# Kernel tuning notes

Hardware: AMD Instinct MI355X
Metric: run time of the kernel (lower is better)

## Reference

```python
import jax
import jax.numpy as jnp
from jax import lax

D_MODEL = 2048
BATCH = 16
SEQ = 256
DEPTH = 2
DEC_BATCH = 8
DEC_SEQ = 1024
PAST_LEN = 512

GRID_W = 64
N_BRANCH = 4
BRANCH_W = D_MODEL // N_BRANCH
NA_HEAD_DIM = 64
NA_HEADS = BRANCH_W // NA_HEAD_DIM
NA_WIN_ROWS = 8
NA_WIN_COLS = 16
RPB_ROWS = 2 * NA_WIN_ROWS - 1
RPB_COLS = 2 * NA_WIN_COLS - 1
ROPE_BASE = 10000.0
ATTN_BLOCK = 128
GMLP_CHUNK = 128
GMLP_GROUPS = 4
GMLP_GROUP_CH = BRANCH_W // GMLP_GROUPS
FNET_GROUPS = 4
FNET_GROUP_CH = BRANCH_W // FNET_GROUPS
POOL_WINDOWS = (2, 4, 8, 16)
POOL_GROUP_CH = BRANCH_W // len(POOL_WINDOWS)
MIX_WIDTH = N_BRANCH * BRANCH_W
D_FF = 4 * D_MODEL
EPS = 1e-6
NEG_INF = -1e30
IN_COLS = 7 * BRANCH_W + N_BRANCH * D_MODEL
SPLIT_POINTS = tuple(BRANCH_W * i for i in range(1, 8))


def rmsnorm(x, g):
    xf = x.astype(jnp.float32)
    y = xf * lax.rsqrt(jnp.mean(xf * xf, axis=-1, keepdims=True) + EPS)
    return (y * g.astype(jnp.float32)).astype(x.dtype)


def axial_angles(n):
    t = jnp.arange(n)
    pos = jnp.stack([t // GRID_W, t % GRID_W], axis=-1).astype(jnp.float32)
    half = NA_HEAD_DIM // 2
    inv = 1.0 / (ROPE_BASE ** (jnp.arange(0, half, 2, dtype=jnp.float32) / half))
    return pos[:, :, None] * inv


def apply_axial_rope(x, ang):
    B, N, H, Dh = x.shape
    xs = x.astype(jnp.float32).reshape(B, N, H, 2, 2, Dh // 4)
    cos = jnp.cos(ang)[None, :, None]
    sin = jnp.sin(ang)[None, :, None]
    x1 = xs[..., 0, :]
    x2 = xs[..., 1, :]
    out = jnp.stack([x1 * cos - x2 * sin, x1 * sin + x2 * cos], axis=-2)
    return out.reshape(x.shape).astype(x.dtype)


def context_attention(q, k, v):
    B, S, H, Dh = q.shape
    nb = S // ATTN_BLOCK
    scale = Dh ** -0.5
    kt = k.transpose(0, 2, 1, 3)
    vt = v.transpose(0, 2, 1, 3)
    qb = q.reshape(B, nb, ATTN_BLOCK, H, Dh).transpose(1, 0, 2, 3, 4)

    def block(qi):
        s = jnp.einsum('bqhd,bhkd->bhqk', qi, kt).astype(jnp.float32) * scale
        p = jax.nn.softmax(s, axis=-1).astype(vt.dtype)
        return jnp.einsum('bhqk,bhkd->bqhd', p, vt)

    o = lax.map(block, qb)
    return o.transpose(1, 0, 2, 3, 4).reshape(B, S, H * Dh), kt, vt


def latent_neighbourhood_attention(q, k, v, k_ctx, v_ctx, rpb):
    B, N, H, Dh = q.shape
    rows = N // GRID_W
    wr = min(NA_WIN_ROWS, rows)
    scale = Dh ** -0.5
    ang = axial_angles(N)
    qr = apply_axial_rope(q, ang).reshape(B, rows, GRID_W, H, Dh)
    kr = apply_axial_rope(k, ang).reshape(B, rows, GRID_W, H, Dh)
    qp = q.reshape(B, rows, GRID_W, H, Dh)
    vg = v.reshape(B, rows, GRID_W, H, Dh)
    cq = jnp.arange(GRID_W)
    cs = jnp.clip(cq - NA_WIN_COLS // 2, 0, GRID_W - NA_WIN_COLS)
    kc = jnp.arange(GRID_W)
    col_ok = (kc[None, :] >= cs[:, None]) & (kc[None, :] < cs[:, None] + NA_WIN_COLS)
    col_mask = jnp.where(col_ok, 0.0, NEG_INF).astype(jnp.float32)
    dc_idx = jnp.clip(kc[None, :] - cq[:, None], -(NA_WIN_COLS - 1), NA_WIN_COLS - 1) + NA_WIN_COLS - 1
    rpb_c = rpb[:, :, dc_idx]

    def row_block(r):
        rs = jnp.clip(r - NA_WIN_ROWS // 2, 0, rows - wr)
        q_r = lax.dynamic_index_in_dim(qr, r, axis=1, keepdims=False)
        qp_r = lax.dynamic_index_in_dim(qp, r, axis=1, keepdims=False)
        k_b = lax.dynamic_slice_in_dim(kr, rs, wr, axis=1)
        v_b = lax.dynamic_slice_in_dim(vg, rs, wr, axis=1)
        dr_idx = rs + jnp.arange(wr) - r + NA_WIN_ROWS - 1
        bias = jnp.take(rpb_c, dr_idx, axis=1).transpose(0, 2, 1, 3).astype(jnp.float32)
        bias = bias + col_mask[None, :, None, :]
        s_loc = jnp.einsum('bqhd,bwkhd->bhqwk', q_r, k_b).astype(jnp.float32) * scale + bias[None]
        s_ctx = jnp.einsum('bqhd,bhld->bhql', qp_r, k_ctx).astype(jnp.float32) * scale
        s = jnp.concatenate([s_loc.reshape(B, H, GRID_W, wr * GRID_W), s_ctx], axis=-1)
        p = jax.nn.softmax(s, axis=-1).astype(v.dtype)
        p_loc = p[..., :wr * GRID_W].reshape(B, H, GRID_W, wr, GRID_W)
        p_ctx = p[..., wr * GRID_W:]
        return (jnp.einsum('bhqwk,bwkhd->bqhd', p_loc, v_b)
                + jnp.einsum('bhql,bhld->bqhd', p_ctx, v_ctx))

    o = lax.map(row_block, jnp.arange(rows))
    return o.transpose(1, 0, 2, 3, 4).reshape(B, N, H * Dh)


def spatial_gating(u, vg, norm_g, w_s, b_s):
    B, N, _ = u.shape
    u = jax.nn.gelu(u)
    vg = rmsnorm(jax.nn.gelu(vg), norm_g)
    vc = vg.reshape(B, N // GMLP_CHUNK, GMLP_CHUNK, GMLP_GROUPS, GMLP_GROUP_CH)
    mixed = jnp.einsum('gpq,bnqgc->bnpgc', w_s, vc) + b_s.T[None, None, :, :, None]
    return u * mixed.reshape(B, N, BRANCH_W)


def fourier_mix(xf):
    B, N, _ = xf.shape
    z = xf.astype(jnp.float32).reshape(B, N, FNET_GROUPS, FNET_GROUP_CH)
    y = jnp.fft.fft2(z, axes=(1, 3), norm='ortho').real
    return y.reshape(B, N, BRANCH_W).astype(xf.dtype)


def multiscale_pool(xp, w_pool, pool_scale):
    B, N, _ = xp.shape
    xf = xp.astype(jnp.float32).reshape(B, N, len(POOL_WINDOWS), POOL_GROUP_CH)
    csum = jnp.concatenate([jnp.zeros_like(xf[:, :1]), jnp.cumsum(xf, axis=1)], axis=1)
    t = jnp.arange(N)
    means = []
    for gi, w in enumerate(POOL_WINDOWS):
        lo = jnp.clip(t - w // 2, 0, N - 1)
        hi = jnp.clip(t + w // 2 - 1, 0, N - 1)
        cg = csum[:, :, gi]
        s = jnp.take(cg, hi + 1, axis=1) - jnp.take(cg, lo, axis=1)
        means.append(s / (hi - lo + 1).astype(jnp.float32)[None, :, None])
    pooled = (jnp.stack(means, axis=2) - xf).astype(xp.dtype)
    y = jnp.einsum('bngc,gcd->bngd', pooled, w_pool).reshape(B, N, BRANCH_W)
    return y * pool_scale


def token_mixers(h, ctx_kv, w_in, b_gate, q_norm_g, k_norm_g, rpb, gmlp_norm_g,
                 w_spatial, b_spatial, w_pool, pool_scale, w_branch, w_out):
    B, N, _ = h.shape
    q, k, v, u, vg, xf, xp, gl = jnp.split(h @ w_in, SPLIT_POINTS, axis=-1)
    q = rmsnorm(q.reshape(B, N, NA_HEADS, NA_HEAD_DIM), q_norm_g)
    k = rmsnorm(k.reshape(B, N, NA_HEADS, NA_HEAD_DIM), k_norm_g)
    v = v.reshape(B, N, NA_HEADS, NA_HEAD_DIM)
    if ctx_kv is None:
        a, kt, vt = context_attention(q, k, v)
        kv = (kt, vt)
    else:
        a = latent_neighbourhood_attention(q, k, v, ctx_kv[0], ctx_kv[1], rpb)
        kv = None
    branches = (a,
                spatial_gating(u, vg, gmlp_norm_g, w_spatial, b_spatial),
                fourier_mix(xf),
                multiscale_pool(xp, w_pool, pool_scale))
    gates = jax.nn.sigmoid(gl + b_gate).reshape(B, N, N_BRANCH, D_MODEL)
    merged = gates[:, :, 0] * (branches[0] @ w_branch[0:BRANCH_W])
    for i in range(1, N_BRANCH):
        merged = merged + gates[:, :, i] * (branches[i] @ w_branch[i * BRANCH_W:(i + 1) * BRANCH_W])
    return merged @ w_out, kv


def trunk_layer(x, cond, ctx_kv, norm1_g, w_in, b_gate, q_norm_g, k_norm_g, rpb, gmlp_norm_g,
                w_spatial, b_spatial, w_pool, pool_scale, w_branch, w_out, norm2_g,
                w_mlp1, w_mlp2, w_ada, b_ada):
    m = jax.nn.silu(cond) @ w_ada + b_ada
    sh1, sc1, g1, sh2, sc2, g2 = [t[:, None, :] for t in jnp.split(m, 6, axis=-1)]
    h = rmsnorm(x, norm1_g) * (1 + sc1) + sh1
    mix, kv = token_mixers(h, ctx_kv, w_in, b_gate, q_norm_g, k_norm_g, rpb, gmlp_norm_g,
                           w_spatial, b_spatial, w_pool, pool_scale, w_branch, w_out)
    x = x + g1 * mix
    h2 = rmsnorm(x, norm2_g) * (1 + sc2) + sh2
    x = x + g2 * (jnp.square(jax.nn.relu(h2 @ w_mlp1)) @ w_mlp2)
    return x, kv


def setup_inputs(seed: int = 0) -> dict:
    key = jax.random.key(seed)
    ks = jax.random.split(key, 24)
    f32 = jnp.float32
    nrm = lambda k, shape, s: jax.random.normal(k, shape, f32) * s
    kv_shape = (DEC_BATCH, DEPTH, NA_HEADS, PAST_LEN, NA_HEAD_DIM)
    return {
        'x_prompt': nrm(ks[0], (BATCH, SEQ, D_MODEL), 1.0),
        'x_sample': nrm(ks[1], (DEC_BATCH, DEC_SEQ, D_MODEL), 1.0),
        'cache_k': nrm(ks[2], kv_shape, 1.0),
        'cache_v': nrm(ks[3], kv_shape, 1.0),
        'c': nrm(ks[4], (DEC_BATCH, D_MODEL), 1.0),
        'c_ctx': nrm(ks[5], (D_MODEL,), 1.0),
        'norm1_g': 1.0 + nrm(ks[6], (DEPTH, D_MODEL), 0.02),
        'w_in': nrm(ks[7], (DEPTH, D_MODEL, IN_COLS), D_MODEL ** -0.5),
        'b_gate': nrm(ks[8], (DEPTH, N_BRANCH * D_MODEL), 0.02),
        'q_norm_g': 1.0 + nrm(ks[9], (DEPTH, NA_HEAD_DIM), 0.02),
        'k_norm_g': 1.0 + nrm(ks[10], (DEPTH, NA_HEAD_DIM), 0.02),
        'rpb': nrm(ks[11], (DEPTH, NA_HEADS, RPB_ROWS, RPB_COLS), 0.1),
        'gmlp_norm_g': 1.0 + nrm(ks[12], (DEPTH, BRANCH_W), 0.02),
        'w_spatial': nrm(ks[13], (DEPTH, GMLP_GROUPS, GMLP_CHUNK, GMLP_CHUNK), GMLP_CHUNK ** -0.5),
        'b_spatial': 1.0 + nrm(ks[14], (DEPTH, GMLP_GROUPS, GMLP_CHUNK), 0.02),
        'w_pool': nrm(ks[15], (DEPTH, len(POOL_WINDOWS), POOL_GROUP_CH, POOL_GROUP_CH), POOL_GROUP_CH ** -0.5),
        'pool_scale': 1.0 + nrm(ks[16], (DEPTH, BRANCH_W), 0.02),
        'w_branch': nrm(ks[17], (DEPTH, MIX_WIDTH, D_MODEL), BRANCH_W ** -0.5),
        'w_out': nrm(ks[18], (DEPTH, D_MODEL, D_MODEL), D_MODEL ** -0.5),
        'norm2_g': 1.0 + nrm(ks[19], (DEPTH, D_MODEL), 0.02),
        'w_mlp1': nrm(ks[20], (DEPTH, D_MODEL, D_FF), D_MODEL ** -0.5),
        'w_mlp2': nrm(ks[21], (DEPTH, D_FF, D_MODEL), D_FF ** -0.5),
        'w_ada': nrm(ks[22], (DEPTH, D_MODEL, 6 * D_MODEL), D_MODEL ** -0.5),
        'b_ada': nrm(ks[23], (DEPTH, 6 * D_MODEL), 0.02),
    }


def reference(x_prompt, x_sample, cache_k, cache_v, c, c_ctx, norm1_g, w_in, b_gate,
              q_norm_g, k_norm_g, rpb, gmlp_norm_g, w_spatial, b_spatial, w_pool, pool_scale,
              w_branch, w_out, norm2_g, w_mlp1, w_mlp2, w_ada, b_ada):
    layer_weights = (norm1_g, w_in, b_gate, q_norm_g, k_norm_g, rpb, gmlp_norm_g, w_spatial,
                     b_spatial, w_pool, pool_scale, w_branch, w_out, norm2_g, w_mlp1, w_mlp2,
                     w_ada, b_ada)
    yp = x_prompt
    new_k = []
    new_v = []
    for l in range(DEPTH):
        yp, (k_l, v_l) = trunk_layer(yp, c_ctx[None, :], None, *[w[l] for w in layer_weights])
        new_k.append(k_l)
        new_v.append(v_l)
    ys = x_sample
    for l in range(DEPTH):
        ys, _ = trunk_layer(ys, c, (cache_k[:, l], cache_v[:, l]), *[w[l] for w in layer_weights])
    new_cache_k = jnp.stack(new_k, axis=1)
    new_cache_v = jnp.stack(new_v, axis=1)
    return (yp, ys, new_cache_k, new_cache_v)
```

## Files before the change

### kernel.hip

```cpp
#include <hip/hip_runtime.h>
#include <hip/hip_cooperative_groups.h>
#include <cstdio>
#include <cstdint>
namespace cg = cooperative_groups;


#ifndef N_LAUNCH_MODE
#define N_LAUNCH_MODE 1
#endif

#define LAS __attribute__((address_space(3)))
typedef unsigned short bf16_t;
typedef short bf16x8 __attribute__((ext_vector_type(8)));
typedef float f32x4 __attribute__((ext_vector_type(4)));
typedef float f32x2 __attribute__((ext_vector_type(2)));
typedef unsigned u32x4 __attribute__((ext_vector_type(4)));
typedef unsigned u32x2 __attribute__((ext_vector_type(2)));

constexpr int DM = 2048, NTOK = 12288, NCTXT = 4096, DFF = 8192, INC = 11776;
constexpr int NCOND = 9;
constexpr size_t MiB = 1u << 20;
constexpr size_t O_CTL = 0, O_WINT = 1 * MiB, O_WBT = 97 * MiB, O_WOT = 113 * MiB, O_W1T = 129 * MiB, O_W2T = 193 * MiB,
                 O_WFN = 257 * MiB, O_WBD = 261 * MiB, O_BDP = 265 * MiB, O_CS = 266 * MiB, O_DFT256 = 267 * MiB, O_DFT1024 = 268 * MiB,
                 O_WSB = 272 * MiB, O_MODP = 273 * MiB, O_MOD = 287 * MiB, O_CK = 288 * MiB, O_VTC = 296 * MiB, O_H = 304 * MiB,
                 O_ZM = 352 * MiB, O_ZG = 448 * MiB, O_QP = 640 * MiB, O_QR = 652 * MiB, O_KB = 660 * MiB, O_VT = 672 * MiB,
                 O_VNT = 684 * MiB, O_TT = 696 * MiB, O_BR = 720 * MiB, WS_NEED = 768 * MiB;
constexpr size_t OUTK = (size_t)NTOK * DM, OUTV = OUTK + (size_t)16 * 2 * 8 * 256 * 64;
constexpr int LDS_BYTES = 147456;
constexpr int NPHASE = 2 + 9 * 2;

struct Args { const float* in[24]; float* out; unsigned char* ws; int ph_lo, ph_hi; };
enum { I_XP = 0, I_XS, I_CK, I_CV, I_C, I_CCTX, I_N1G, I_WIN, I_BGATE, I_QNG, I_KNG, I_RPB, I_GNG, I_WSP, I_BSP, I_WPOOL, I_PSC, I_WBR, I_WOUT, I_N2G, I_W1, I_W2, I_WADA, I_BADA };

typedef __bf16 bf16x2_t __attribute__((ext_vector_type(2)));
__device__ __forceinline__ unsigned cvt_pk_bf16(float lo, float hi) { const f32x2 v = {lo, hi}; const bf16x2_t b = __builtin_convertvector(v, bf16x2_t); return __builtin_bit_cast(unsigned, b); }
__device__ __forceinline__ float bf2f(unsigned short u) { return __uint_as_float(((unsigned)u) << 16); }
__device__ __forceinline__ float bflo(unsigned u) { return __uint_as_float(u << 16); }
__device__ __forceinline__ float bfhi(unsigned u) { return __uint_as_float(u & 0xffff0000u); }
__device__ __forceinline__ bf16_t f2bf(float f) { return (bf16_t)(cvt_pk_bf16(f, 0.f) & 0xffffu); }
__device__ __forceinline__ float wave_sum(float v) {
#pragma unroll
    for (int o = 1; o < 64; o <<= 1) v += __shfl_xor(v, o);
    return v;
}
__device__ __forceinline__ float fast_exp(float x) { return __builtin_amdgcn_exp2f(x * 1.44269504089f); }
__device__ __forceinline__ float sigmoidf_(float x) { return __builtin_amdgcn_rcpf(1.0f + fast_exp(-x)); }
__device__ __forceinline__ float gelu_tanh(float x) { const float u = 0.7978845608f * (x + 0.044715f * x * x * x); return x * sigmoidf_(2.0f * u); }
#define LDS_WAIT() asm volatile("s_waitcnt lgkmcnt(0)" ::: "memory")
#define VM_WAIT() asm volatile("s_waitcnt vmcnt(0)" ::: "memory")

namespace pg8 {
constexpr int BM = 256, BK = 64, HALF = 128, HTB = HALF * BK * 2, STAGE_BYTES = 8 * HTB;
__device__ __forceinline__ int lds_byte(int r, int c) { const int st = (r >> 4) * 2 + (c >> 5), rr = r & 15, cc = c & 31, ob = rr * 64 + cc * 2; return st * 1024 + (ob ^ (((ob >> 9) & 1) << 5)); }
__device__ __forceinline__ void stage_rc(int b, int& R, int& C) { const int st = b / 1024, sb = b % 1024, swz = sb ^ (((sb >> 9) & 1) << 5); R = (st >> 1) * 16 + swz / 64; C = (st & 1) * 32 + (swz % 64) / 2; }
__device__ __forceinline__ int perm32(int rho) { const int n = rho >> 4, i = rho & 15; return 8 * (i >> 2) + 4 * n + (i & 3); }

struct Unit { const char* A; const char* B; int orow0, orow1, ocol, aux; };
__device__ __forceinline__ void tile_map(int L, int nM, int nN, int& pm, int& pn) {
    const int nwg = nM * nN; int wgid = L;
    { const int q = nwg / 8, r = nwg % 8, xcd = wgid % 8, off = wgid / 8; wgid = (xcd < r ? xcd * (q + 1) : r * (q + 1) + (xcd - r) * q) + off; }
    const int nig = 8 * nN, gid = wgid / nig, fm = gid * 8, gsz = (nM - fm) < 8 ? (nM - fm) : 8;
    pm = fm + ((wgid % nig) % gsz); pn = (wgid % nig) / gsz;
}
template <class Epi, class Sched>
__device__ __forceinline__ void gemm_phase(LAS unsigned char* lds, const int lda, const int ldb, const int K, const Sched& S, const Epi& E) {
    int tid = threadIdx.x; asm volatile("" : "+v"(tid));
    const int wid = __builtin_amdgcn_readfirstlane(tid >> 6), lane = tid & 63, wr = wid >> 2, wc = wid & 3, fr = lane & 15, fq = lane >> 4;
    const int nt = K / BK;
    unsigned voffA[2], voffB[2];
#pragma unroll
    for (int i = 0; i < 2; ++i) { int R, C; stage_rc(tid * 16 + i * 8192, R, C); const int Rb = (R & ~31) + perm32(R & 31);
        voffA[i] = (unsigned)(R * lda + C) * 2u; voffB[i] = (unsigned)(Rb * ldb + C) * 2u; }
    const size_t kstep = (size_t)(BK * 2);
    const size_t hstepA = (size_t)HALF * lda * 2, hstepB = (size_t)HALF * ldb * 2;
    const unsigned ldsw = (unsigned)wid * 1024u;
    const int aoff = lds_byte(wr * 64 + fr, fq * 8), boff = lds_byte(wc * 32 + fr, fq * 8);
#define PG8_SA(b, h) (((b) * 2 + (h)) * HTB)
#define PG8_SB(b, h) ((4 + (b) * 2 + (h)) * HTB)
#define PG8_STAGE(bufoff, gbase, voff) do { _Pragma("unroll") for (int _i = 0; _i < 2; ++_i) \
        __builtin_amdgcn_global_load_lds((const unsigned*)((const char*)(gbase) + (voff)[_i]), (LAS unsigned*)(lds + (bufoff) + ldsw + _i * 8192), 16, 0, 0); } while (0)
#define PG8_LDA(dst, b, h) do { _Pragma("unroll") for (int m = 0; m < 4; ++m) _Pragma("unroll") for (int k = 0; k < 2; ++k) dst[m][k] = *(const LAS bf16x8*)(lds + PG8_SA(b, h) + aoff + m * 2048 + k * 1024); } while (0)
#define PG8_LDB(dst, b, h) do { _Pragma("unroll") for (int n = 0; n < 2; ++n) _Pragma("unroll") for (int k = 0; k < 2; ++k) dst[n][k] = *(const LAS bf16x8*)(lds + PG8_SB(b, h) + boff + n * 2048 + k * 1024); } while (0)
#define PG8_MMA(ai, bj, At, Bt) do { __builtin_amdgcn_s_setprio(1); _Pragma("unroll") for (int m = 0; m < 4; ++m) _Pragma("unroll") for (int n = 0; n < 2; ++n) _Pragma("unroll") for (int k = 0; k < 2; ++k) \
        acc[ai][bj][m][n] = __builtin_amdgcn_mfma_f32_16x16x32_bf16(Bt[n][k], At[m][k], acc[ai][bj][m][n], 0, 0, 0); __builtin_amdgcn_s_setprio(0); } while (0)
#define PG8_WAIT_V(n) asm volatile("s_waitcnt vmcnt(" #n ")" ::: "memory")
#define PG8_WAIT_L(n) asm volatile("s_waitcnt lgkmcnt(" #n ")" ::: "memory")
#define PG8_BAR __builtin_amdgcn_s_barrier()
#define PG8_SCHED __builtin_amdgcn_sched_barrier(0)
    Unit cur, nxt; int ui = 0;
    if (!S.next(0, cur)) return;
    f32x4 acc[2][2][4][2];
#pragma unroll
    for (int a = 0; a < 2; ++a)
#pragma unroll
        for (int b = 0; b < 2; ++b)
#pragma unroll
            for (int m = 0; m < 4; ++m)
#pragma unroll
                for (int n = 0; n < 2; ++n) acc[a][b][m][n] = (f32x4){0.f, 0.f, 0.f, 0.f};
    bf16x8 At[4][2], B0[2][2], B1[2][2];
    const char* cA = cur.A; const char* cB = cur.B;
    PG8_STAGE(PG8_SB(0, 0), cB, voffB); PG8_STAGE(PG8_SB(0, 1), cB + hstepB, voffB); PG8_STAGE(PG8_SA(0, 0), cA, voffA); PG8_STAGE(PG8_SA(0, 1), cA + hstepA, voffA);
    if (wr == 1) PG8_BAR;
    PG8_WAIT_V(2); PG8_BAR;
    PG8_STAGE(PG8_SB(1, 0), cB + kstep, voffB); PG8_STAGE(PG8_SA(1, 0), cA + kstep, voffA); PG8_STAGE(PG8_SB(1, 1), cB + hstepB + kstep, voffB);
    PG8_WAIT_V(6); PG8_BAR;
    for (;;) {
        const bool has_next = S.next(ui + 1, nxt);
        const char* nA = has_next ? nxt.A : cA; const char* nB = has_next ? nxt.B : cB;
        for (int t = 0; t < nt; t += 2) {
            const bool last = (t == nt - 2);
            const char* a1 = cA + (size_t)(t + 1) * kstep;
            const char* a2 = last ? nA : cA + (size_t)(t + 2) * kstep; const char* b2 = last ? nB : cB + (size_t)(t + 2) * kstep;
            const char* a3 = a2 + kstep; const char* b3 = b2 + kstep;
            PG8_LDB(B0, 0, 0); PG8_LDB(B1, 0, 1); PG8_SCHED; PG8_LDA(At, 0, 0); PG8_STAGE(PG8_SA(1, 1), a1 + hstepA, voffA);
            PG8_WAIT_V(8); PG8_WAIT_L(0); PG8_BAR; PG8_MMA(0, 0, At, B0); PG8_MMA(0, 1, At, B1); PG8_BAR; PG8_SCHED;
            PG8_LDA(At, 0, 1); PG8_STAGE(PG8_SB(0, 0), b2, voffB); PG8_STAGE(PG8_SB(0, 1), b2 + hstepB, voffB); PG8_STAGE(PG8_SA(0, 0), a2, voffA);
            PG8_WAIT_V(8); PG8_WAIT_L(0); PG8_BAR; PG8_MMA(1, 0, At, B0); PG8_MMA(1, 1, At, B1); PG8_BAR; PG8_SCHED;
            PG8_LDB(B0, 1, 0); PG8_LDB(B1, 1, 1); PG8_SCHED; PG8_LDA(At, 1, 0); PG8_STAGE(PG8_SA(0, 1), a2 + hstepA, voffA);
            PG8_WAIT_V(8); PG8_WAIT_L(0); PG8_BAR; PG8_MMA(0, 0, At, B0); PG8_MMA(0, 1, At, B1); PG8_BAR; PG8_SCHED;
            PG8_LDA(At, 1, 1); PG8_STAGE(PG8_SB(1, 0), b3, voffB); PG8_STAGE(PG8_SB(1, 1), b3 + hstepB, voffB); PG8_STAGE(PG8_SA(1, 0), a3, voffA);
            PG8_WAIT_V(8); PG8_WAIT_L(0); PG8_BAR; PG8_MMA(1, 0, At, B0); PG8_MMA(1, 1, At, B1); PG8_BAR; PG8_SCHED;
            if constexpr (Epi::MID) { if (((t + 2) & 7) == 0 && t + 2 < nt) E.mid(acc, cur, (t + 2) >> 3, wr, wc, fr, fq); }
        }
        if (wr == 0) PG8_BAR;
        E(acc, cur, wr, wc, fr, fq);
        if (!has_next) break;
#pragma unroll
        for (int a = 0; a < 2; ++a)
#pragma unroll
            for (int b = 0; b < 2; ++b)
#pragma unroll
                for (int m = 0; m < 4; ++m)
#pragma unroll
                    for (int n = 0; n < 2; ++n) acc[a][b][m][n] = (f32x4){0.f, 0.f, 0.f, 0.f};
        cur = nxt; cA = nA; cB = nB; ++ui;
        if (wr == 1) PG8_BAR;
    }
    PG8_WAIT_V(0);
    PG8_BAR;
#undef PG8_SA
#undef PG8_SB
#undef PG8_STAGE
#undef PG8_LDA
#undef PG8_LDB
#undef PG8_MMA
#undef PG8_WAIT_V
#undef PG8_WAIT_L
#undef PG8_BAR
#undef PG8_SCHED
}

struct SchedMN {
    const char* A; const char* B; int lda, ldb, nM, nN, G, c, ocol_off, lim, split, L0, nsplit, khalf_bytes;
    __device__ __forceinline__ bool next(int i, Unit& u) const {
        int L, kh = 0, aux = 0;
        if (!split) { L = i * G + c; if (c < 0 || L >= lim) return false; }
        else { if (i > 0 || c >= 2 * nsplit) return false; const int j = c >> 1; kh = c & 1; L = L0 + j; aux = (j << 2) | 2 | kh; }
        int pm, pn; tile_map(L, nM, nN, pm, pn);
        u.A = A + (size_t)pm * 256 * lda * 2 + (size_t)kh * khalf_bytes; u.B = B + (size_t)pn * 256 * ldb * 2 + (size_t)kh * khalf_bytes;
        u.orow0 = pm * 256; u.orow1 = pm * 256 + 128; u.ocol = pn * 256 + ocol_off; u.aux = aux; return true;
    }
};
struct SchedBR {
    const char* A; const char* B; int G, c;
    __device__ __forceinline__ bool next(int i, Unit& u) const {
#ifdef EXP_B3
        const int L = i * G + c; if (L >= 48 * 8) return false;
        const int b = 3; int pm, pn; tile_map(L, 48, 8, pm, pn);
#else
        const int L = (i >> 2) * G + c; if (L >= 48 * 8) return false;
        const int b = i & 3; int pm, pn; tile_map(L, 48, 8, pm, pn);
#endif
        u.A = A + (size_t)pm * 256 * 2048 * 2 + b * 1024; u.B = B + (size_t)pn * 256 * 2048 * 2 + b * 1024; u.orow0 = pm * 256; u.orow1 = pm * 256 + 128; u.ocol = pn * 256; u.aux = b; return true;
    }
};
struct SchedFold {
    const char* A0; const char* B0; int mode, c;
    __device__ __forceinline__ bool next(int i, Unit& u) const {
        if (i > 0 || c < 0) return false;
        if (mode == 0) { if (c >= 64) return false; const int l = c >> 5, g = (c >> 3) & 3, pn = c & 7;
            u.A = A0; u.B = B0 + ((size_t)(l * 4 + g) * 2048 + pn * 256) * 128 * 2; u.orow0 = l * 12288 + 2560 + g * 128; u.orow1 = l * 12288 + 3072 + g * 128; u.ocol = pn * 256; u.aux = g; }
        else { if (c >= 32) return false; const int l = c >> 4, pm = (c & 15) >> 1, pn = c & 1;
            u.A = A0 + ((size_t)l * 2048 + pm * 256) * 512 * 2; u.B = B0 + ((size_t)l * 512 + pn * 256) * 512 * 2; u.orow0 = l * 2048 + pm * 256; u.orow1 = u.orow0 + 128; u.ocol = 1536 + pn * 256; u.aux = 0; }
        return true;
    }
};
struct SchedDFT {
    const char* Amat; const char* TT; int latent, c;
    __device__ __forceinline__ bool next(int i, Unit& u) const {
        if (i > 0 || c < 0) return false;
        if (latent) { if (c >= 64) return false; const int bb = c >> 3, pm = (c & 7) >> 1, pn = c & 1;
            u.A = Amat + (size_t)pm * 256 * 2048 * 2; u.B = TT + ((size_t)bb * 512 + pn * 256) * 2048 * 2; u.orow0 = NCTXT + bb * 1024 + pm * 256; u.orow1 = u.orow0 + 128; u.ocol = 1024 + pn * 256; }
        else { if (c >= 32) return false; const int bb = c >> 1, pn = c & 1;
            u.A = Amat; u.B = TT + ((size_t)bb * 512 + pn * 256) * 512 * 2; u.orow0 = bb * 256; u.orow1 = u.orow0 + 128; u.ocol = 1024 + pn * 256; }
        u.aux = 0; return true;
    }
};

__device__ __forceinline__ u32x4 pack8(const f32x4 v0, const f32x4 v1) { u32x4 w; w.x = cvt_pk_bf16(v0[0], v0[1]); w.y = cvt_pk_bf16(v0[2], v0[3]); w.z = cvt_pk_bf16(v1[0], v1[1]); w.w = cvt_pk_bf16(v1[2], v1[3]); return w; }
struct EpiStore {
    static constexpr bool MID = false;
    bf16_t* O; int ldc;
    __device__ __forceinline__ void operator()(const f32x4 (&acc)[2][2][4][2], const Unit& u, int wr, int wc, int fr, int fq) const {
        asm volatile("" : "+v"(fr), "+v"(fq));
#pragma unroll
        for (int ai = 0; ai < 2; ++ai)
#pragma unroll
            for (int m = 0; m < 4; ++m) { bf16_t* rowp = O + (size_t)((ai ? u.orow1 : u.orow0) + wr * 64 + m * 16 + fr) * ldc + u.ocol + wc * 32 + 8 * fq;
#pragma unroll
                for (int bj = 0; bj < 2; ++bj) *(u32x4*)(rowp + bj * 128) = pack8(acc[ai][bj][m][0], acc[ai][bj][m][1]); }
    }
};
struct EpiZ {
    static constexpr bool MID = false;
    bf16_t* Zm; bf16_t* Zg; const float* bgate;
    __device__ __forceinline__ void operator()(const f32x4 (&acc)[2][2][4][2], const Unit& u, int wr, int wc, int fr, int fq) const {
        asm volatile("" : "+v"(fr), "+v"(fq));
        const int pn = u.ocol >> 8; const int cb = wc * 32 + 8 * fq;
        if (pn >= 16) {
            const int col0 = u.ocol - 4096 + cb;
            f32x4 bv[2][2];
#pragma unroll
            for (int bj = 0; bj < 2; ++bj)
#pragma unroll
                for (int n = 0; n < 2; ++n) bv[bj][n] = *(const f32x4*)(bgate + col0 + bj * 128 + 4 * n);
#pragma unroll
            for (int ai = 0; ai < 2; ++ai)
#pragma unroll
                for (int m = 0; m < 4; ++m) { bf16_t* rowp = Zg + (size_t)((ai ? u.orow1 : u.orow0) + wr * 64 + m * 16 + fr) * 8192 + col0;
#pragma unroll
                    for (int bj = 0; bj < 2; ++bj) { f32x4 v0 = acc[ai][bj][m][0] + bv[bj][0], v1 = acc[ai][bj][m][1] + bv[bj][1];
#pragma unroll
                        for (int e = 0; e < 4; ++e) { v0[e] = sigmoidf_(v0[e]); v1[e] = sigmoidf_(v1[e]); }
                        *(u32x4*)(rowp + bj * 128) = pack8(v0, v1); } }
        } else {
            const bool gel = (pn >= 6 && pn < 10);
#pragma unroll
            for (int ai = 0; ai < 2; ++ai)
#pragma unroll
                for (int m = 0; m < 4; ++m) { bf16_t* rowp = Zm + (size_t)((ai ? u.orow1 : u.orow0) + wr * 64 + m * 16 + fr) * 4096 + u.ocol + cb;
#pragma unroll
                    for (int bj = 0; bj < 2; ++bj) { f32x4 v0 = acc[ai][bj][m][0], v1 = acc[ai][bj][m][1];
                        if (gel) {
#pragma unroll
                            for (int e = 0; e < 4; ++e) { v0[e] = gelu_tanh(v0[e]); v1[e] = gelu_tanh(v1[e]); } }
                        *(u32x4*)(rowp + bj * 128) = pack8(v0, v1); } }
        }
    }
};
struct EpiHid {
    static constexpr bool MID = false;
    bf16_t* O;
    __device__ __forceinline__ void operator()(const f32x4 (&acc)[2][2][4][2], const Unit& u, int wr, int wc, int fr, int fq) const {
        asm volatile("" : "+v"(fr), "+v"(fq));
#pragma unroll
        for (int ai = 0; ai < 2; ++ai)
#pragma unroll
            for (int m = 0; m < 4; ++m) { bf16_t* rowp = O + (size_t)((ai ? u.orow1 : u.orow0) + wr * 64 + m * 16 + fr) * DFF + u.ocol + wc * 32 + 8 * fq;
#pragma unroll
                for (int bj = 0; bj < 2; ++bj) { f32x4 v0 = acc[ai][bj][m][0], v1 = acc[ai][bj][m][1];
#pragma unroll
                    for (int e = 0; e < 4; ++e) { const float a = fmaxf(v0[e], 0.f), b = fmaxf(v1[e], 0.f); v0[e] = a * a; v1[e] = b * b; }
                    *(u32x4*)(rowp + bj * 128) = pack8(v0, v1); } }
    }
};
__device__ __forceinline__ void ho_send(const f32x4 (&acc)[2][2][4][2], unsigned long long* sb, unsigned* flag, int tidp) {
#pragma unroll
    for (int ai = 0; ai < 2; ++ai)
#pragma unroll
        for (int m = 0; m < 4; ++m)
#pragma unroll
            for (int bj = 0; bj < 2; ++bj)
#pragma unroll
                for (int n = 0; n < 2; ++n) { const f32x4 v = acc[ai][bj][m][n]; unsigned long long* p = sb + (size_t)((((ai * 4 + m) * 2 + bj) * 2 + n) * 1024);
                    __hip_atomic_store(p, ((unsigned long long)__float_as_uint(v[1]) << 32) | __float_as_uint(v[0]), __ATOMIC_RELAXED, __HIP_MEMORY_SCOPE_AGENT);
                    __hip_atomic_store(p + 1, ((unsigned long long)__float_as_uint(v[3]) << 32) | __float_as_uint(v[2]), __ATOMIC_RELAXED, __HIP_MEMORY_SCOPE_AGENT); }
    asm volatile("s_waitcnt vmcnt(0)" ::: "memory");
    __syncthreads();
    if (tidp == 0) __hip_atomic_store(flag, 1u, __ATOMIC_RELEASE, __HIP_MEMORY_SCOPE_AGENT);
}
__device__ __forceinline__ void ho_wait(unsigned* flag, int tidp) {
    if (tidp == 0) { unsigned spin = 0; while (__hip_atomic_load(flag, __ATOMIC_ACQUIRE, __HIP_MEMORY_SCOPE_AGENT) == 0u) { __builtin_amdgcn_s_sleep(2); if (++spin > (1u << 24)) break; } }
    __syncthreads();
}
__device__ __forceinline__ f32x4 ho_get(unsigned long long* sb, int ai, int m, int bj, int n) {
    unsigned long long* p = sb + (size_t)((((ai * 4 + m) * 2 + bj) * 2 + n) * 1024);
    const unsigned long long a0 = __hip_atomic_load(p, __ATOMIC_RELAXED, __HIP_MEMORY_SCOPE_AGENT), a1 = __hip_atomic_load(p + 1, __ATOMIC_RELAXED, __HIP_MEMORY_SCOPE_AGENT);
    return (f32x4){__uint_as_float((unsigned)a0), __uint_as_float((unsigned)(a0 >> 32)), __uint_as_float((unsigned)a1), __uint_as_float((unsigned)(a1 >> 32))};
}
struct EpiRes {
    static constexpr bool MID = false;
    const float* xp; const float* xs; float* out; const float* mod; int gsel;
    float* S; unsigned* flags;
    __device__ __forceinline__ void operator()(const f32x4 (&acc)[2][2][4][2], const Unit& u, int wr, int wc, int fr, int fq) const {
        asm volatile("" : "+v"(fr), "+v"(fq));
        const int sp = u.aux & 2, jt = u.aux >> 2;
        const int tidp = (wr * 4 + wc) * 64 + fq * 16 + fr;
        unsigned long long* sb = (unsigned long long*)(S + (size_t)jt * 65536) + (size_t)tidp * 2;
        if (sp && (u.aux & 1)) { ho_send(acc, sb, flags + jt * 16, tidp); return; }
        if (sp) ho_wait(flags + jt * 16, tidp);
        const int pm = u.orow0 >> 8; const int cond = pm < 16 ? 0 : 1 + ((pm - 16) >> 2);
        const int col0 = u.ocol + wc * 32 + 8 * fq;
        const float* gp = mod + ((size_t)cond * 6 + gsel) * 2048 + col0;
        f32x4 gv[2][2];
#pragma unroll
        for (int bj = 0; bj < 2; ++bj)
#pragma unroll
            for (int n = 0; n < 2; ++n) gv[bj][n] = *(const f32x4*)(gp + bj * 128 + 4 * n);
        const float* src = pm < 16 ? xp : xs - (size_t)NCTXT * DM;
#pragma unroll
        for (int ai = 0; ai < 2; ++ai)
#pragma unroll
            for (int m = 0; m < 4; ++m) { const size_t off = (size_t)((ai ? u.orow1 : u.orow0) + wr * 64 + m * 16 + fr) * DM + col0;
#pragma unroll
                for (int bj = 0; bj < 2; ++bj)
#pragma unroll
                    for (int n = 0; n < 2; ++n) { const f32x4 xv = *(const f32x4*)(src + off + bj * 128 + 4 * n);
                        f32x4 v = acc[ai][bj][m][n];
                        if (sp) v += ho_get(sb, ai, m, bj, n);
                        *(f32x4*)(out + off + bj * 128 + 4 * n) = xv + gv[bj][n] * v; }
                if (m & 1) asm volatile("" ::: "memory"); }
    }
};
struct EpiBR {
    static constexpr bool MID = true;
    const bf16_t* Zg; bf16_t* merged; float* S; unsigned* flags;
    __device__ __forceinline__ void scale(f32x4 (&acc)[2][2][4][2], const Unit& u, int b, bool ratio, int wr, int wc, int fr, int fq) const {
        const int col0 = u.ocol + wc * 32 + 8 * fq;
#pragma unroll
        for (int ai = 0; ai < 2; ++ai) {
            u32x4 gw[4][2], nw[4][2];
#pragma unroll
            for (int m = 0; m < 4; ++m)
#pragma unroll
                for (int bj = 0; bj < 2; ++bj) { const bf16_t* gp = Zg + (size_t)((ai ? u.orow1 : u.orow0) + wr * 64 + m * 16 + fr) * 8192 + b * 2048 + col0 + bj * 128;
                    gw[m][bj] = *(const u32x4*)gp; if (ratio) nw[m][bj] = *(const u32x4*)(gp + 2048); }
#pragma unroll
            for (int m = 0; m < 4; ++m)
#pragma unroll
                for (int bj = 0; bj < 2; ++bj) { const u32x4 g4 = gw[m][bj];
                    float g[8] = {bflo(g4.x), bfhi(g4.x), bflo(g4.y), bfhi(g4.y), bflo(g4.z), bfhi(g4.z), bflo(g4.w), bfhi(g4.w)};
#pragma unroll
                    for (int e = 0; e < 8; ++e) g[e] = fmaxf(g[e], 1e-6f);
                    if (ratio) { const u32x4 n4 = nw[m][bj];
                        const float gn[8] = {bflo(n4.x), bfhi(n4.x), bflo(n4.y), bfhi(n4.y), bflo(n4.z), bfhi(n4.z), bflo(n4.w), bfhi(n4.w)};
#pragma unroll
                        for (int e = 0; e < 8; ++e) g[e] *= __builtin_amdgcn_rcpf(fmaxf(gn[e], 1e-6f)); }
                    f32x4 v0 = acc[ai][bj][m][0], v1 = acc[ai][bj][m][1];
                    v0[0] *= g[0]; v0[1] *= g[1]; v0[2] *= g[2]; v0[3] *= g[3]; v1[0] *= g[4]; v1[1] *= g[5]; v1[2] *= g[6]; v1[3] *= g[7];
                    acc[ai][bj][m][0] = v0; acc[ai][bj][m][1] = v1; }
            asm volatile("" ::: "memory"); }
    }
    __device__ __forceinline__ void mid(f32x4 (&acc)[2][2][4][2], const Unit& u, int seg, int wr, int wc, int fr, int fq) const {
        asm volatile("" : "+v"(fr), "+v"(fq));
        const int base = (u.aux & 2) ? (u.aux & 1) * 2 : 0;
        scale(acc, u, base + seg - 1, true, wr, wc, fr, fq);
    }
    __device__ __forceinline__ void operator()(f32x4 (&acc)[2][2][4][2], const Unit& u, int wr, int wc, int fr, int fq) const {
        asm volatile("" : "+v"(fr), "+v"(fq));
        const int sp = u.aux & 2, kh = u.aux & 1, jt = u.aux >> 2;
        const int tidp = (wr * 4 + wc) * 64 + fq * 16 + fr;
        unsigned long long* sb = (unsigned long long*)(S + (size_t)jt * 65536) + (size_t)tidp * 2;
        scale(acc, u, sp ? kh * 2 + 1 : 3, false, wr, wc, fr, fq);
        if (sp && kh) { ho_send(acc, sb, flags + jt * 16, tidp); return; }
        if (sp) ho_wait(flags + jt * 16, tidp);
        const int col0 = u.ocol + wc * 32 + 8 * fq;
#pragma unroll
        for (int ai = 0; ai < 2; ++ai)
#pragma unroll
            for (int m = 0; m < 4; ++m) { const size_t row = (size_t)((ai ? u.orow1 : u.orow0) + wr * 64 + m * 16 + fr);
#pragma unroll
                for (int bj = 0; bj < 2; ++bj) { f32x4 v0 = acc[ai][bj][m][0], v1 = acc[ai][bj][m][1];
                    if (sp) { v0 += ho_get(sb, ai, m, bj, 0); v1 += ho_get(sb, ai, m, bj, 1); }
                    *(u32x4*)(merged + row * DM + col0 + bj * 128) = pack8(v0, v1); }
                asm volatile("" ::: "memory"); }
    }
};
}

__device__ __forceinline__ void transpose_item(const float* W, int N, int k0, int n0, bf16_t* D, int ldo, int dn0, int dk0, LAS float* scr, int lane) {
#pragma unroll 8
    for (int i = 0; i < 32; ++i) { const int kk = 2 * i + (lane >> 5); scr[kk * 33 + (lane & 31)] = W[(size_t)(k0 + kk) * N + n0 + (lane & 31)]; }
    LDS_WAIT(); asm volatile("" ::: "memory");
    const int c = lane & 7;
#pragma unroll
    for (int j = 0; j < 4; ++j) { const int n = (lane >> 3) + 8 * j; const LAS float* s = scr + (8 * c) * 33 + n;
        u32x4 o; o.x = cvt_pk_bf16(s[0 * 33], s[1 * 33]); o.y = cvt_pk_bf16(s[2 * 33], s[3 * 33]); o.z = cvt_pk_bf16(s[4 * 33], s[5 * 33]); o.w = cvt_pk_bf16(s[6 * 33], s[7 * 33]);
        *(u32x4*)(D + (size_t)(dn0 + n) * ldo + dk0 + 8 * c) = o; }
    LDS_WAIT(); asm volatile("" ::: "memory");
}

__device__ __forceinline__ void phase_p0(const Args& a, LAS unsigned char* lds, int tid, int lane, int wave, int G, int bid) {
    unsigned char* ws = a.ws;
    LAS float* scr = (LAS float*)(lds + wave * 16384);
    const int gw = bid * 8 + wave, NGW = G * 8;
    if (bid == 0 && tid < 16) ((unsigned*)(ws + O_CTL))[64 * tid] = 0u;
    if (bid == 0 && tid < 32) ((unsigned*)(ws + O_CTL))[1024 + 64 * tid] = 0u;
    constexpr int IT_WIN = 32 * 368, IT_WBR = 32 * 64, IT_WOUT = 32 * 64, IT_W1 = 32 * 256, IT_W2 = 128 * 64, IT_L = IT_WIN + IT_WBR + IT_WOUT + IT_W1 + IT_W2;
    constexpr int IT_CV = 128 * 16;
    for (int it = gw; it < 2 * IT_L + IT_CV; it += NGW) {
        if (it >= 2 * IT_L) {
            const int r = it - 2 * IT_L, mtx = r >> 4, kb = (r >> 1) & 7, nb = r & 1;
            transpose_item(a.in[I_CV] + (size_t)mtx * 512 * 64, 64, kb * 64, nb * 32, (bf16_t*)(ws + O_VTC) + (size_t)mtx * 64 * 512, 512, nb * 32, kb * 64, scr, lane);
            continue;
        }
        const int l = it / IT_L; int r = it % IT_L;
        if (r < IT_WIN) {
            const int kb = r / 368, nb = r % 368, k0 = kb * 64, n0 = nb * 32;
            const float* W = a.in[I_WIN] + (size_t)l * DM * INC;
            if (n0 >= 2560 && n0 < 3072) {
                const int g = (n0 - 2560) >> 7, c0 = (n0 - 2560) & 127;
                bf16_t* D = (bf16_t*)(ws + O_WFN) + ((size_t)(l * 4 + g) * 2048) * 128;
#pragma unroll 8
                for (int i = 0; i < 32; ++i) { const int kk = 2 * i + (lane >> 5); D[(size_t)(k0 + kk) * 128 + c0 + (lane & 31)] = f2bf(W[(size_t)(k0 + kk) * INC + n0 + (lane & 31)]); }
            } else {
                const int dn0 = n0 < 2560 ? n0 : n0 + 512;
                transpose_item(W, INC, k0, n0, (bf16_t*)(ws + O_WINT) + (size_t)l * 12288 * 2048, 2048, dn0, k0, scr, lane);
            }
            continue;
        } r -= IT_WIN;
        if (r < IT_WBR) {
            const int kb = r / 64, nb = r % 64, k0 = kb * 64, n0 = nb * 32;
            const float* W = a.in[I_WBR] + (size_t)l * DM * DM;
            if (k0 < 1536) transpose_item(W, DM, k0, n0, (bf16_t*)(ws + O_WBT) + (size_t)l * DM * DM, 2048, n0, k0, scr, lane);
            else transpose_item(W, DM, k0, n0, (bf16_t*)(ws + O_WBD) + (size_t)l * DM * 512, 512, n0, k0 - 1536, scr, lane);
            continue;
        } r -= IT_WBR;
        if (r < IT_WOUT) { const int kb = r / 64, nb = r % 64; transpose_item(a.in[I_WOUT] + (size_t)l * DM * DM, DM, kb * 64, nb * 32, (bf16_t*)(ws + O_WOT) + (size_t)l * DM * DM, 2048, nb * 32, kb * 64, scr, lane); continue; } r -= IT_WOUT;
        if (r < IT_W1) { const int kb = r / 256, nb = r % 256; transpose_item(a.in[I_W1] + (size_t)l * DM * DFF, DFF, kb * 64, nb * 32, (bf16_t*)(ws + O_W1T) + (size_t)l * DFF * DM, 2048, nb * 32, kb * 64, scr, lane); continue; } r -= IT_W1;
        { const int kb = r / 64, nb = r % 64; transpose_item(a.in[I_W2] + (size_t)l * DFF * DM, DM, kb * 64, nb * 32, (bf16_t*)(ws + O_W2T) + (size_t)l * DM * DFF, 8192, nb * 32, kb * 64, scr, lane); }
    }
    const int gt = bid * 512 + tid, NGT = G * 512;
    for (int i = gt; i < 2 * 512 * 512; i += NGT) {
        const int l = i >> 18, c = (i >> 9) & 511, d = i & 511; float v = 0.f;
        if ((c >> 7) == (d >> 7)) v = a.in[I_WPOOL][(((size_t)l * 4 + (c >> 7)) * 128 + (c & 127)) * 128 + (d & 127)] * a.in[I_PSC][l * 512 + d];
        ((bf16_t*)(ws + O_BDP))[i] = f2bf(v);
    }
    for (int i = gt; i < 256 * 256; i += NGT) {
        const int r = i >> 8, c = i & 255, cp = r & 127; const float t = (float)((cp * c) & 127) * (2.0f / 128.0f);
        ((bf16_t*)(ws + O_CS))[i] = f2bf(c < 128 ? (r < 128 ? cospif(t) : sinpif(t)) * 0.08838834764831845f : 0.f);
    }
    for (int i = gt; i < 256 * 512; i += NGT) {
        const int k = i >> 9, c = i & 511, n = c & 255; const float t = (float)((k * n) & 255) * (2.0f / 256.0f);
        ((bf16_t*)(ws + O_DFT256))[i] = f2bf((c < 256 ? cospif(t) : -sinpif(t)) * 0.0625f);
    }
    for (int i = gt; i < 1024 * 2048; i += NGT) {
        const int k = i >> 11, c = i & 2047, n = c & 1023; const float t = (float)((k * n) & 1023) * (2.0f / 1024.0f);
        ((bf16_t*)(ws + O_DFT1024))[i] = f2bf((c < 1024 ? cospif(t) : -sinpif(t)) * 0.03125f);
    }
    for (int i = gt; i < 2 * 4 * 128 * 128; i += NGT) ((bf16_t*)(ws + O_WSB))[i] = f2bf(a.in[I_WSP][i]);
    for (int i = gt; i < 8 * 2 * 8 * 512 * 64 / 4; i += NGT) { const f32x4 v = ((const f32x4*)a.in[I_CK])[i]; u32x2 w; w.x = cvt_pk_bf16(v[0], v[1]); w.y = cvt_pk_bf16(v[2], v[3]); ((u32x2*)(ws + O_CK))[i] = w; }
    __syncthreads();
    for (int it = gw; it < 2 * 16 * 48; it += NGW) {
        const int l = it / 768, rem = it % 768, dch = rem / 48, cb = rem % 48, j0 = cb * 256 + lane * 4, d0 = dch * 128;
        for (int i = lane; i < NCOND * 128; i += 64) { const int cond = i >> 7, d = i & 127; const float x = cond == 0 ? a.in[I_CCTX][d0 + d] : a.in[I_C][(size_t)(cond - 1) * DM + d0 + d]; scr[i] = x * sigmoidf_(x); }
        LDS_WAIT(); asm volatile("" ::: "memory");
        f32x4 acc[NCOND];
#pragma unroll
// ... 578 lines not shown
```

Measured before the change: 3.872 ms.

## Balance split-K handoff so each half exchanges and finalizes half the output rows

In split-K GEMM phases, the two K-halves previously had one side send its full 256-row accumulator to the other, which then reduced and wrote all rows alone. Now each workgroup orders its A row-halves differently via a per-unit half-stride (hA), sends only the half it does not own, waits for the partner's half, and reduces and writes its own 128 rows. This halves handoff traffic per side and balances the epilogue, at the cost of a symmetric two-way wait in which both partners must be resident.

```diff
diff --git a/kernel.hip b/kernel.hip
--- a/kernel.hip
+++ b/kernel.hip
@@ -55,7 +55,7 @@
 __device__ __forceinline__ void stage_rc(int b, int& R, int& C) { const int st = b / 1024, sb = b % 1024, swz = sb ^ (((sb >> 9) & 1) << 5); R = (st >> 1) * 16 + swz / 64; C = (st & 1) * 32 + (swz % 64) / 2; }
 __device__ __forceinline__ int perm32(int rho) { const int n = rho >> 4, i = rho & 15; return 8 * (i >> 2) + 4 * n + (i & 3); }
 
-struct Unit { const char* A; const char* B; int orow0, orow1, ocol, aux; };
+struct Unit { const char* A; const char* B; long hA; int orow0, orow1, ocol, aux; };
 __device__ __forceinline__ void tile_map(int L, int nM, int nN, int& pm, int& pn) {
     const int nwg = nM * nN; int wgid = L;
     { const int q = nwg / 8, r = nwg % 8, xcd = wgid % 8, off = wgid / 8; wgid = (xcd < r ? xcd * (q + 1) : r * (q + 1) + (xcd - r) * q) + off; }
@@ -72,7 +72,7 @@
     for (int i = 0; i < 2; ++i) { int R, C; stage_rc(tid * 16 + i * 8192, R, C); const int Rb = (R & ~31) + perm32(R & 31);
         voffA[i] = (unsigned)(R * lda + C) * 2u; voffB[i] = (unsigned)(Rb * ldb + C) * 2u; }
     const size_t kstep = (size_t)(BK * 2);
-    const size_t hstepA = (size_t)HALF * lda * 2, hstepB = (size_t)HALF * ldb * 2;
+    const size_t hstepB = (size_t)HALF * ldb * 2;
     const unsigned ldsw = (unsigned)wid * 1024u;
     const int aoff = lds_byte(wr * 64 + fr, fq * 8), boff = lds_byte(wc * 32 + fr, fq * 8);
 #define PG8_SA(b, h) (((b) * 2 + (h)) * HTB)
@@ -99,25 +99,25 @@
 #pragma unroll
                 for (int n = 0; n < 2; ++n) acc[a][b][m][n] = (f32x4){0.f, 0.f, 0.f, 0.f};
     bf16x8 At[4][2], B0[2][2], B1[2][2];
-    const char* cA = cur.A; const char* cB = cur.B;
-    PG8_STAGE(PG8_SB(0, 0), cB, voffB); PG8_STAGE(PG8_SB(0, 1), cB + hstepB, voffB); PG8_STAGE(PG8_SA(0, 0), cA, voffA); PG8_STAGE(PG8_SA(0, 1), cA + hstepA, voffA);
+    const char* cA = cur.A; const char* cB = cur.B; long chA = cur.hA;
+    PG8_STAGE(PG8_SB(0, 0), cB, voffB); PG8_STAGE(PG8_SB(0, 1), cB + hstepB, voffB); PG8_STAGE(PG8_SA(0, 0), cA, voffA); PG8_STAGE(PG8_SA(0, 1), cA + chA, voffA);
     if (wr == 1) PG8_BAR;
     PG8_WAIT_V(2); PG8_BAR;
     PG8_STAGE(PG8_SB(1, 0), cB + kstep, voffB); PG8_STAGE(PG8_SA(1, 0), cA + kstep, voffA); PG8_STAGE(PG8_SB(1, 1), cB + hstepB + kstep, voffB);
     PG8_WAIT_V(6); PG8_BAR;
     for (;;) {
         const bool has_next = S.next(ui + 1, nxt);
-        const char* nA = has_next ? nxt.A : cA; const char* nB = has_next ? nxt.B : cB;
+        const char* nA = has_next ? nxt.A : cA; const char* nB = has_next ? nxt.B : cB; const long nhA = has_next ? nxt.hA : chA;
         for (int t = 0; t < nt; t += 2) {
             const bool last = (t == nt - 2);
             const char* a1 = cA + (size_t)(t + 1) * kstep;
             const char* a2 = last ? nA : cA + (size_t)(t + 2) * kstep; const char* b2 = last ? nB : cB + (size_t)(t + 2) * kstep;
-            const char* a3 = a2 + kstep; const char* b3 = b2 + kstep;
-            PG8_LDB(B0, 0, 0); PG8_LDB(B1, 0, 1); PG8_SCHED; PG8_LDA(At, 0, 0); PG8_STAGE(PG8_SA(1, 1), a1 + hstepA, voffA);
+            const char* a3 = a2 + kstep; const char* b3 = b2 + kstep; const long h2 = last ? nhA : chA;
+            PG8_LDB(B0, 0, 0); PG8_LDB(B1, 0, 1); PG8_SCHED; PG8_LDA(At, 0, 0); PG8_STAGE(PG8_SA(1, 1), a1 + chA, voffA);
             PG8_WAIT_V(8); PG8_WAIT_L(0); PG8_BAR; PG8_MMA(0, 0, At, B0); PG8_MMA(0, 1, At, B1); PG8_BAR; PG8_SCHED;
             PG8_LDA(At, 0, 1); PG8_STAGE(PG8_SB(0, 0), b2, voffB); PG8_STAGE(PG8_SB(0, 1), b2 + hstepB, voffB); PG8_STAGE(PG8_SA(0, 0), a2, voffA);
             PG8_WAIT_V(8); PG8_WAIT_L(0); PG8_BAR; PG8_MMA(1, 0, At, B0); PG8_MMA(1, 1, At, B1); PG8_BAR; PG8_SCHED;
-            PG8_LDB(B0, 1, 0); PG8_LDB(B1, 1, 1); PG8_SCHED; PG8_LDA(At, 1, 0); PG8_STAGE(PG8_SA(0, 1), a2 + hstepA, voffA);
+            PG8_LDB(B0, 1, 0); PG8_LDB(B1, 1, 1); PG8_SCHED; PG8_LDA(At, 1, 0); PG8_STAGE(PG8_SA(0, 1), a2 + h2, voffA);
             PG8_WAIT_V(8); PG8_WAIT_L(0); PG8_BAR; PG8_MMA(0, 0, At, B0); PG8_MMA(0, 1, At, B1); PG8_BAR; PG8_SCHED;
             PG8_LDA(At, 1, 1); PG8_STAGE(PG8_SB(1, 0), b3, voffB); PG8_STAGE(PG8_SB(1, 1), b3 + hstepB, voffB); PG8_STAGE(PG8_SA(1, 0), a3, voffA);
             PG8_WAIT_V(8); PG8_WAIT_L(0); PG8_BAR; PG8_MMA(1, 0, At, B0); PG8_MMA(1, 1, At, B1); PG8_BAR; PG8_SCHED;
@@ -134,7 +134,7 @@
                 for (int m = 0; m < 4; ++m)
 #pragma unroll
                     for (int n = 0; n < 2; ++n) acc[a][b][m][n] = (f32x4){0.f, 0.f, 0.f, 0.f};
-        cur = nxt; cA = nA; cB = nB; ++ui;
+        cur = nxt; cA = nA; cB = nB; chA = nhA; ++ui;
         if (wr == 1) PG8_BAR;
     }
     PG8_WAIT_V(0);
@@ -158,8 +158,10 @@
         if (!split) { L = i * G + c; if (c < 0 || L >= lim) return false; }
         else { if (i > 0 || c >= 2 * nsplit) return false; const int j = c >> 1; kh = c & 1; L = L0 + j; aux = (j << 2) | 2 | kh; }
         int pm, pn; tile_map(L, nM, nN, pm, pn);
-        u.A = A + (size_t)pm * 256 * lda * 2 + (size_t)kh * khalf_bytes; u.B = B + (size_t)pn * 256 * ldb * 2 + (size_t)kh * khalf_bytes;
-        u.orow0 = pm * 256; u.orow1 = pm * 256 + 128; u.ocol = pn * 256 + ocol_off; u.aux = aux; return true;
+        const long h = (long)128 * lda * 2;
+        u.A = A + (size_t)pm * 256 * lda * 2 + (size_t)kh * khalf_bytes + (kh ? h : 0); u.B = B + (size_t)pn * 256 * ldb * 2 + (size_t)kh * khalf_bytes;
+        u.hA = kh ? -h : h;
+        u.orow0 = pm * 256 + (kh ? 128 : 0); u.orow1 = pm * 256 + (kh ? 0 : 128); u.ocol = pn * 256 + ocol_off; u.aux = aux; return true;
     }
 };
 struct SchedBR {
@@ -172,7 +174,7 @@
         const int L = (i >> 2) * G + c; if (L >= 48 * 8) return false;
         const int b = i & 3; int pm, pn; tile_map(L, 48, 8, pm, pn);
 #endif
-        u.A = A + (size_t)pm * 256 * 2048 * 2 + b * 1024; u.B = B + (size_t)pn * 256 * 2048 * 2 + b * 1024; u.orow0 = pm * 256; u.orow1 = pm * 256 + 128; u.ocol = pn * 256; u.aux = b; return true;
+        u.A = A + (size_t)pm * 256 * 2048 * 2 + b * 1024; u.B = B + (size_t)pn * 256 * 2048 * 2 + b * 1024; u.hA = (long)128 * 2048 * 2; u.orow0 = pm * 256; u.orow1 = pm * 256 + 128; u.ocol = pn * 256; u.aux = b; return true;
     }
 };
 struct SchedFold {
@@ -180,9 +182,9 @@
     __device__ __forceinline__ bool next(int i, Unit& u) const {
         if (i > 0 || c < 0) return false;
         if (mode == 0) { if (c >= 64) return false; const int l = c >> 5, g = (c >> 3) & 3, pn = c & 7;
-            u.A = A0; u.B = B0 + ((size_t)(l * 4 + g) * 2048 + pn * 256) * 128 * 2; u.orow0 = l * 12288 + 2560 + g * 128; u.orow1 = l * 12288 + 3072 + g * 128; u.ocol = pn * 256; u.aux = g; }
+            u.A = A0; u.hA = (long)128 * 256 * 2; u.B = B0 + ((size_t)(l * 4 + g) * 2048 + pn * 256) * 128 * 2; u.orow0 = l * 12288 + 2560 + g * 128; u.orow1 = l * 12288 + 3072 + g * 128; u.ocol = pn * 256; u.aux = g; }
         else { if (c >= 32) return false; const int l = c >> 4, pm = (c & 15) >> 1, pn = c & 1;
-            u.A = A0 + ((size_t)l * 2048 + pm * 256) * 512 * 2; u.B = B0 + ((size_t)l * 512 + pn * 256) * 512 * 2; u.orow0 = l * 2048 + pm * 256; u.orow1 = u.orow0 + 128; u.ocol = 1536 + pn * 256; u.aux = 0; }
+            u.A = A0 + ((size_t)l * 2048 + pm * 256) * 512 * 2; u.hA = (long)128 * 512 * 2; u.B = B0 + ((size_t)l * 512 + pn * 256) * 512 * 2; u.orow0 = l * 2048 + pm * 256; u.orow1 = u.orow0 + 128; u.ocol = 1536 + pn * 256; u.aux = 0; }
         return true;
     }
 };
@@ -191,9 +193,9 @@
     __device__ __forceinline__ bool next(int i, Unit& u) const {
         if (i > 0 || c < 0) return false;
         if (latent) { if (c >= 64) return false; const int bb = c >> 3, pm = (c & 7) >> 1, pn = c & 1;
-            u.A = Amat + (size_t)pm * 256 * 2048 * 2; u.B = TT + ((size_t)bb * 512 + pn * 256) * 2048 * 2; u.orow0 = NCTXT + bb * 1024 + pm * 256; u.orow1 = u.orow0 + 128; u.ocol = 1024 + pn * 256; }
+            u.A = Amat + (size_t)pm * 256 * 2048 * 2; u.hA = (long)128 * 2048 * 2; u.B = TT + ((size_t)bb * 512 + pn * 256) * 2048 * 2; u.orow0 = NCTXT + bb * 1024 + pm * 256; u.orow1 = u.orow0 + 128; u.ocol = 1024 + pn * 256; }
         else { if (c >= 32) return false; const int bb = c >> 1, pn = c & 1;
-            u.A = Amat; u.B = TT + ((size_t)bb * 512 + pn * 256) * 512 * 2; u.orow0 = bb * 256; u.orow1 = u.orow0 + 128; u.ocol = 1024 + pn * 256; }
+            u.A = Amat; u.hA = (long)128 * 512 * 2; u.B = TT + ((size_t)bb * 512 + pn * 256) * 512 * 2; u.orow0 = bb * 256; u.orow1 = u.orow0 + 128; u.ocol = 1024 + pn * 256; }
         u.aux = 0; return true;
     }
 };
@@ -267,15 +269,13 @@
 };
 __device__ __forceinline__ void ho_send(const f32x4 (&acc)[2][2][4][2], unsigned long long* sb, unsigned* flag, int tidp) {
 #pragma unroll
-    for (int ai = 0; ai < 2; ++ai)
-#pragma unroll
-        for (int m = 0; m < 4; ++m)
-#pragma unroll
-            for (int bj = 0; bj < 2; ++bj)
-#pragma unroll
-                for (int n = 0; n < 2; ++n) { const f32x4 v = acc[ai][bj][m][n]; unsigned long long* p = sb + (size_t)((((ai * 4 + m) * 2 + bj) * 2 + n) * 1024);
-                    __hip_atomic_store(p, ((unsigned long long)__float_as_uint(v[1]) << 32) | __float_as_uint(v[0]), __ATOMIC_RELAXED, __HIP_MEMORY_SCOPE_AGENT);
-                    __hip_atomic_store(p + 1, ((unsigned long long)__float_as_uint(v[3]) << 32) | __float_as_uint(v[2]), __ATOMIC_RELAXED, __HIP_MEMORY_SCOPE_AGENT); }
+    for (int m = 0; m < 4; ++m)
+#pragma unroll
+        for (int bj = 0; bj < 2; ++bj)
+#pragma unroll
+            for (int n = 0; n < 2; ++n) { const f32x4 v = acc[1][bj][m][n]; unsigned long long* p = sb + (size_t)(((m * 2 + bj) * 2 + n) * 1024);
+                __hip_atomic_store(p, ((unsigned long long)__float_as_uint(v[1]) << 32) | __float_as_uint(v[0]), __ATOMIC_RELAXED, __HIP_MEMORY_SCOPE_AGENT);
+                __hip_atomic_store(p + 1, ((unsigned long long)__float_as_uint(v[3]) << 32) | __float_as_uint(v[2]), __ATOMIC_RELAXED, __HIP_MEMORY_SCOPE_AGENT); }
     asm volatile("s_waitcnt vmcnt(0)" ::: "memory");
     __syncthreads();
     if (tidp == 0) __hip_atomic_store(flag, 1u, __ATOMIC_RELEASE, __HIP_MEMORY_SCOPE_AGENT);
@@ -284,8 +284,8 @@
     if (tidp == 0) { unsigned spin = 0; while (__hip_atomic_load(flag, __ATOMIC_ACQUIRE, __HIP_MEMORY_SCOPE_AGENT) == 0u) { __builtin_amdgcn_s_sleep(2); if (++spin > (1u << 24)) break; } }
     __syncthreads();
 }
-__device__ __forceinline__ f32x4 ho_get(unsigned long long* sb, int ai, int m, int bj, int n) {
-    unsigned long long* p = sb + (size_t)((((ai * 4 + m) * 2 + bj) * 2 + n) * 1024);
+__device__ __forceinline__ f32x4 ho_get(unsigned long long* sb, int m, int bj, int n) {
+    unsigned long long* p = sb + (size_t)(((m * 2 + bj) * 2 + n) * 1024);
     const unsigned long long a0 = __hip_atomic_load(p, __ATOMIC_RELAXED, __HIP_MEMORY_SCOPE_AGENT), a1 = __hip_atomic_load(p + 1, __ATOMIC_RELAXED, __HIP_MEMORY_SCOPE_AGENT);
     return (f32x4){__uint_as_float((unsigned)a0), __uint_as_float((unsigned)(a0 >> 32)), __uint_as_float((unsigned)a1), __uint_as_float((unsigned)(a1 >> 32))};
 }
@@ -297,9 +297,10 @@
         asm volatile("" : "+v"(fr), "+v"(fq));
         const int sp = u.aux & 2, jt = u.aux >> 2;
         const int tidp = (wr * 4 + wc) * 64 + fq * 16 + fr;
-        unsigned long long* sb = (unsigned long long*)(S + (size_t)jt * 65536) + (size_t)tidp * 2;
-        if (sp && (u.aux & 1)) { ho_send(acc, sb, flags + jt * 16, tidp); return; }
-        if (sp) ho_wait(flags + jt * 16, tidp);
+        const int kh = u.aux & 1;
+        unsigned long long* sbs = (unsigned long long*)(S + (size_t)jt * 65536 + kh * 32768) + (size_t)tidp * 2;
+        unsigned long long* sb = (unsigned long long*)(S + (size_t)jt * 65536 + (1 - kh) * 32768) + (size_t)tidp * 2;
+        if (sp) { ho_send(acc, sbs, flags + jt * 16 + kh * 8, tidp); ho_wait(flags + jt * 16 + (1 - kh) * 8, tidp); }
         const int pm = u.orow0 >> 8; const int cond = pm < 16 ? 0 : 1 + ((pm - 16) >> 2);
         const int col0 = u.ocol + wc * 32 + 8 * fq;
         const float* gp = mod + ((size_t)cond * 6 + gsel) * 2048 + col0;
@@ -310,7 +311,8 @@
             for (int n = 0; n < 2; ++n) gv[bj][n] = *(const f32x4*)(gp + bj * 128 + 4 * n);
         const float* src = pm < 16 ? xp : xs - (size_t)NCTXT * DM;
 #pragma unroll
-        for (int ai = 0; ai < 2; ++ai)
+        for (int ai = 0; ai < 2; ++ai) {
+            if (ai == 1 && sp) break;
 #pragma unroll
             for (int m = 0; m < 4; ++m) { const size_t off = (size_t)((ai ? u.orow1 : u.orow0) + wr * 64 + m * 16 + fr) * DM + col0;
 #pragma unroll
@@ -318,9 +320,9 @@
 #pragma unroll
                     for (int n = 0; n < 2; ++n) { const f32x4 xv = *(const f32x4*)(src + off + bj * 128 + 4 * n);
                         f32x4 v = acc[ai][bj][m][n];
-                        if (sp) v += ho_get(sb, ai, m, bj, n);
+                        if (ai == 0 && sp) v += ho_get(sb, m, bj, n);
                         *(f32x4*)(out + off + bj * 128 + 4 * n) = xv + gv[bj][n] * v; }
-                if (m & 1) asm volatile("" ::: "memory"); }
+                if (m & 1) asm volatile("" ::: "memory"); } }
     }
 };
 struct EpiBR {
@@ -361,20 +363,21 @@
         asm volatile("" : "+v"(fr), "+v"(fq));
         const int sp = u.aux & 2, kh = u.aux & 1, jt = u.aux >> 2;
         const int tidp = (wr * 4 + wc) * 64 + fq * 16 + fr;
-        unsigned long long* sb = (unsigned long long*)(S + (size_t)jt * 65536) + (size_t)tidp * 2;
+        unsigned long long* sbs = (unsigned long long*)(S + (size_t)jt * 65536 + kh * 32768) + (size_t)tidp * 2;
+        unsigned long long* sb = (unsigned long long*)(S + (size_t)jt * 65536 + (1 - kh) * 32768) + (size_t)tidp * 2;
         scale(acc, u, sp ? kh * 2 + 1 : 3, false, wr, wc, fr, fq);
-        if (sp && kh) { ho_send(acc, sb, flags + jt * 16, tidp); return; }
-        if (sp) ho_wait(flags + jt * 16, tidp);
+        if (sp) { ho_send(acc, sbs, flags + jt * 16 + kh * 8, tidp); ho_wait(flags + jt * 16 + (1 - kh) * 8, tidp); }
         const int col0 = u.ocol + wc * 32 + 8 * fq;
 #pragma unroll
-        for (int ai = 0; ai < 2; ++ai)
+        for (int ai = 0; ai < 2; ++ai) {
+            if (ai == 1 && sp) break;
 #pragma unroll
             for (int m = 0; m < 4; ++m) { const size_t row = (size_t)((ai ? u.orow1 : u.orow0) + wr * 64 + m * 16 + fr);
 #pragma unroll
                 for (int bj = 0; bj < 2; ++bj) { f32x4 v0 = acc[ai][bj][m][0], v1 = acc[ai][bj][m][1];
-                    if (sp) { v0 += ho_get(sb, ai, m, bj, 0); v1 += ho_get(sb, ai, m, bj, 1); }
+                    if (ai == 0 && sp) { v0 += ho_get(sb, m, bj, 0); v1 += ho_get(sb, m, bj, 1); }
                     *(u32x4*)(merged + row * DM + col0 + bj * 128) = pack8(v0, v1); }
-                asm volatile("" ::: "memory"); }
+                asm volatile("" ::: "memory"); } }
     }
 };
 }
```

New measurement: 3.858 ms. No clear change (-0.4%).
